# Kernel optimization log

Hardware: AMD Instinct MI355X
Metric: run time of the kernel (lower is better)

The kernel has to match this reference:

```python
import jax, jax.numpy as jnp
from jax import lax

D_MODEL = 1024
BATCH = 8
SEQ = 2048
DEPTH = 4
DEC_BATCH = 128
DEC_SEQ = 8
PAST_LEN = 16384

MIX_WIDTH = D_MODEL // 2
HEAD_SIZE = 64
N_HEADS = MIX_WIDTH // HEAD_SIZE
D_DECAY_LORA = 64
D_AAA_LORA = 64
D_MV_LORA = 32
D_GATE_LORA = 128
POOL_WIDTH = D_MODEL // 2
POOL_WINDOWS = (2, 4, 8, 16)
N_POOL_GROUPS = len(POOL_WINDOWS)
POOL_GROUP = POOL_WIDTH // N_POOL_GROUPS
POOL_BUF = max(POOL_WINDOWS) - 1
D_FF = 4 * D_MODEL
N_BRANCHES = 2
RWKV_COLS = 3 * MIX_WIDTH + D_DECAY_LORA + D_AAA_LORA + D_GATE_LORA
IN_COLS = RWKV_COLS + POOL_WIDTH + N_BRANCHES * D_MODEL
RWKV_SPLITS = (MIX_WIDTH, 2 * MIX_WIDTH, 3 * MIX_WIDTH,
               3 * MIX_WIDTH + D_DECAY_LORA, 3 * MIX_WIDTH + D_DECAY_LORA + D_AAA_LORA)
NORM_EPS = 1e-6
GN_EPS = 64e-5


V_NAMES = ("v0", "v1", "v2")


def rms_norm(x, g):
    xf = x.astype(jnp.float32)
    y = xf * lax.rsqrt(jnp.mean(xf * xf, axis=-1, keepdims=True) + NORM_EPS)
    return (y * g.astype(jnp.float32)).astype(x.dtype)


def ada_mod(c, w, b):
    m = jax.nn.silu(c) @ w + b
    shift, scale, gate = jnp.split(m, 3, axis=-1)
    return shift[:, None], scale[:, None], gate[:, None]


def wkv7_scan(state0, r, decay, k, v, kk, a):
    def step(S, inp):
        r_t, w_t, k_t, v_t, kk_t, a_t = inp
        sa = jnp.einsum("bhvk,bhk->bhv", S, -kk_t)
        S = (S * w_t[:, :, None, :]
             + sa[..., None] * (kk_t * a_t)[:, :, None, :]
             + v_t[..., None] * k_t[:, :, None, :])
        y = jnp.einsum("bhvk,bhk->bhv", S, r_t)
        return S, y
    xs = tuple(jnp.moveaxis(t, 1, 0) for t in (r, decay, k, v, kk, a))
    S, ys = lax.scan(step, state0, xs)
    return jnp.moveaxis(ys, 0, 1), S


def rwkv7_branch(pr, shift_prev, wkv_prev, v_first, lp):
    B, T, _ = pr.shape
    f32 = jnp.float32
    pr_prev = jnp.concatenate([shift_prev[:, None, :].astype(pr.dtype), pr[:, :-1]], axis=1)
    xl = pr + (pr_prev - pr) * lp["mu_shift"]
    r, k, v, xw, xa, xg = jnp.split(xl, RWKV_SPLITS, axis=-1)
    w_logit = (lp["w0"] + jnp.tanh(xw) @ lp["w2"]).astype(f32)
    decay = jnp.exp(-jnp.exp(-jax.nn.softplus(-w_logit) - 0.5))
    a = jax.nn.sigmoid(lp["a0"] + xa @ lp["a2"])
    g = jax.nn.sigmoid(xg) @ lp["g2"]
    if v_first is None:
        v_first = v
    else:
        v = v + (v_first - v) * jax.nn.sigmoid(lp["v0"] + (v @ lp["v1"]) @ lp["v2"])
    heads = lambda t: t.reshape(B, T, N_HEADS, HEAD_SIZE).astype(f32)
    kk = heads(k * lp["k_k"])
    kk = kk * lax.rsqrt(jnp.sum(kk * kk, axis=-1, keepdims=True) + 1e-12)
    k = k * (1 + (a - 1) * lp["k_a"])
    rh, kh, vh, ah = heads(r), heads(k), heads(v), heads(a)
    y, wkv_new = wkv7_scan(wkv_prev.astype(f32), rh, heads(decay), kh, vh, kk, ah)
    mean = jnp.mean(y, axis=-1, keepdims=True)
    var = jnp.mean(jnp.square(y - mean), axis=-1, keepdims=True)
    y = ((y - mean) * lax.rsqrt(var + GN_EPS)).reshape(B, T, MIX_WIDTH)
    y = y * lp["ln_w"].astype(f32) + lp["ln_b"].astype(f32)
    bonus = jnp.sum(rh * kh * lp["r_k"].astype(f32), axis=-1, keepdims=True) * vh
    y = (y + bonus.reshape(B, T, MIX_WIDTH)).astype(pr.dtype) * g
    return y, pr[:, -1], wkv_new, v_first


def pool_branch(pp, pool_prev, pos0, lp):
    B, T, _ = pp.shape
    buf = jnp.concatenate([pool_prev.astype(pp.dtype), pp], axis=1)
    cs = jnp.pad(jnp.cumsum(buf.astype(jnp.float32), axis=1), ((0, 0), (1, 0), (0, 0)))
    pos = pos0 + jnp.arange(T, dtype=jnp.int32)
    hi = cs[:, POOL_BUF + 1:]
    means = []
    for gi, win in enumerate(POOL_WINDOWS):
        ch = slice(gi * POOL_GROUP, (gi + 1) * POOL_GROUP)
        lo = cs[:, POOL_BUF + 1 - win: POOL_BUF + 1 - win + T, ch]
        cnt = jnp.minimum(pos + 1, win).astype(jnp.float32)[None, :, None]
        means.append((hi[..., ch] - lo) / cnt)
    pooled = jnp.concatenate(means, axis=-1).astype(pp.dtype) - pp
    z = jnp.einsum("btgc,gcd->btgd", pooled.reshape(B, T, N_POOL_GROUPS, POOL_GROUP), lp["pool_w"])
    return z.reshape(B, T, POOL_WIDTH) * lp["pool_scale"], buf[:, -POOL_BUF:]


def trunk(x, c, shift0, pool0, wkv0, pos0, W):
    shifts, pools, wkvs = [], [], []
    v_first = None
    for l in range(DEPTH):
        lp = {name: arr[l] for name, arr in W.items() if name not in V_NAMES}
        if l > 0:
            lp.update({name: W[name][l - 1] for name in V_NAMES})
        sh, sc, gt = ada_mod(c, lp["w_ada_mix"], lp["b_ada_mix"])
        h = rms_norm(x, lp["norm_mix"]) * (1 + sc) + sh
        P = h @ lp["w_in"]
        pr, pp, pg = jnp.split(P, [RWKV_COLS, RWKV_COLS + POOL_WIDTH], axis=-1)
        o_r, s_shift, s_wkv, v_first = rwkv7_branch(pr, shift0[l], wkv0[l], v_first, lp)
        o_p, s_pool = pool_branch(pp, pool0[l], pos0, lp)
        g_r, g_p = jnp.split(jax.nn.sigmoid(pg), 2, axis=-1)
        merged = g_r * (o_r @ lp["w_br_rwkv"]) + g_p * (o_p @ lp["w_br_pool"])
        x = x + gt * (merged @ lp["w_out"])
        sh, sc, gt = ada_mod(c, lp["w_ada_mlp"], lp["b_ada_mlp"])
        h = rms_norm(x, lp["norm_mlp"]) * (1 + sc) + sh
        x = x + gt * (jnp.square(jax.nn.relu(h @ lp["w_ff1"])) @ lp["w_ff2"])
        shifts.append(s_shift)
        pools.append(s_pool)
        wkvs.append(s_wkv)
    y = rms_norm(x, W["norm_final"])
    return y, jnp.stack(shifts), jnp.stack(pools), jnp.stack(wkvs)


def setup_inputs(seed: int = 0) -> dict:
    key = jax.random.key(seed)
    ks = iter(jax.random.split(key, 48))
    nrm = lambda shape, s: jax.random.normal(next(ks), shape, jnp.float32) * s
    uni = lambda shape, lo, hi: jax.random.uniform(next(ks), shape, jnp.float32, lo, hi)
    L, D, M = DEPTH, D_MODEL, MIX_WIDTH
    return {
        "x_prompt": nrm((BATCH, SEQ, D), 1.0),
        "x_sample": nrm((DEC_BATCH, DEC_SEQ, D), 1.0),
        "state_shift": nrm((L, DEC_BATCH, RWKV_COLS), 1.0),
        "state_pool": nrm((L, DEC_BATCH, POOL_BUF, POOL_WIDTH), 1.0),
        "state_wkv": nrm((L, DEC_BATCH, N_HEADS, HEAD_SIZE, HEAD_SIZE), 0.3),
        "c_prompt": nrm((BATCH, D), 1.0),
        "c_sample": nrm((DEC_BATCH, D), 1.0),
        "w_ada_mix": nrm((L, D, 3 * D), 0.5 * D ** -0.5),
        "b_ada_mix": nrm((L, 3 * D), 0.02),
        "norm_mix": 1.0 + nrm((L, D), 0.1),
        "w_in": nrm((L, D, IN_COLS), D ** -0.5),
        "mu_shift": uni((L, RWKV_COLS), 0.0, 1.0),
        "w0": uni((L, M), -6.0, 0.0),
        "w2": nrm((L, D_DECAY_LORA, M), 0.1),
        "a0": nrm((L, M), 0.1),
        "a2": nrm((L, D_AAA_LORA, M), D_AAA_LORA ** -0.5),
        "g2": nrm((L, D_GATE_LORA, M), D_GATE_LORA ** -0.5),
        "v0": nrm((L - 1, M), 0.1),
        "v1": nrm((L - 1, M, D_MV_LORA), M ** -0.5),
        "v2": nrm((L - 1, D_MV_LORA, M), D_MV_LORA ** -0.5),
        "k_k": 0.85 + nrm((L, M), 0.05),
        "k_a": 1.0 + nrm((L, M), 0.1),
        "r_k": nrm((L, N_HEADS, HEAD_SIZE), 0.1),
        "ln_w": 1.0 + nrm((L, M), 0.1),
        "ln_b": nrm((L, M), 0.01),
        "pool_w": nrm((L, N_POOL_GROUPS, POOL_GROUP, POOL_GROUP), POOL_GROUP ** -0.5),
        "pool_scale": 1.0 + nrm((L, POOL_WIDTH), 0.1),
        "w_br_rwkv": nrm((L, M, D), M ** -0.5),
        "w_br_pool": nrm((L, POOL_WIDTH, D), POOL_WIDTH ** -0.5),
        "w_out": nrm((L, D, D), D ** -0.5),
        "w_ada_mlp": nrm((L, D, 3 * D), 0.5 * D ** -0.5),
        "b_ada_mlp": nrm((L, 3 * D), 0.02),
        "norm_mlp": 1.0 + nrm((L, D), 0.1),
        "w_ff1": nrm((L, D, D_FF), D ** -0.5),
        "w_ff2": nrm((L, D_FF, D), D_FF ** -0.5),
        "norm_final": 1.0 + nrm((D,), 0.1),
    }


def reference(x_prompt, x_sample, state_shift, state_pool, state_wkv, c_prompt, c_sample,
              w_ada_mix, b_ada_mix, norm_mix, w_in, mu_shift, w0, w2, a0, a2, g2, v0, v1, v2,
              k_k, k_a, r_k, ln_w, ln_b, pool_w, pool_scale, w_br_rwkv, w_br_pool, w_out,
              w_ada_mlp, b_ada_mlp, norm_mlp, w_ff1, w_ff2, norm_final):
    W = {
        "w_ada_mix": w_ada_mix, "b_ada_mix": b_ada_mix, "norm_mix": norm_mix, "w_in": w_in,
        "mu_shift": mu_shift, "w0": w0, "w2": w2, "a0": a0, "a2": a2, "g2": g2,
        "v0": v0, "v1": v1, "v2": v2, "k_k": k_k, "k_a": k_a, "r_k": r_k,
        "ln_w": ln_w, "ln_b": ln_b, "pool_w": pool_w, "pool_scale": pool_scale,
        "w_br_rwkv": w_br_rwkv, "w_br_pool": w_br_pool, "w_out": w_out,
        "w_ada_mlp": w_ada_mlp, "b_ada_mlp": b_ada_mlp, "norm_mlp": norm_mlp,
        "w_ff1": w_ff1, "w_ff2": w_ff2, "norm_final": norm_final,
    }
    Bp = x_prompt.shape[0]
    shift0 = jnp.zeros((DEPTH, Bp, RWKV_COLS), x_prompt.dtype)
    pool0 = jnp.zeros((DEPTH, Bp, POOL_BUF, POOL_WIDTH), x_prompt.dtype)
    wkv0 = jnp.zeros((DEPTH, Bp, N_HEADS, HEAD_SIZE, HEAD_SIZE), jnp.float32)
    y_prompt, shift_p, pool_p, wkv_p = trunk(x_prompt, c_prompt, shift0, pool0, wkv0, 0, W)
    y_sample, shift_s, pool_s, wkv_s = trunk(x_sample, c_sample, state_shift, state_pool,
                                             state_wkv, PAST_LEN, W)
    return (y_prompt, y_sample, shift_p, pool_p, wkv_p, shift_s, pool_s, wkv_s)
```

## Files before the change

### kernel.hip

```cpp
#include <hip/hip_runtime.h>
#include <cstdio>
#include <cstdint>

#ifndef PROBE_DUP
#define PROBE_DUP -1
#endif
#define DUPN(k) ((args.dup == (k)) ? 2 : 1)
#ifndef MK_ONE_LAUNCH
#define MK_ONE_LAUNCH 1
#endif

#define GAS __attribute__((address_space(1)))
#define LAS __attribute__((address_space(3)))
typedef unsigned short bf16;
typedef unsigned v4u __attribute__((ext_vector_type(4)));
typedef unsigned v2u __attribute__((ext_vector_type(2)));
typedef float f32x4 __attribute__((ext_vector_type(4)));
typedef float f32x2 __attribute__((ext_vector_type(2)));
typedef short bf16x8 __attribute__((ext_vector_type(8)));

constexpr int D = 1024, DEPTH = 4, NSEQ_P = 8, T_P = 2048, NSEQ_S = 128, T_S = 8;
constexpr int MP = NSEQ_P * T_P, MS = NSEQ_S * T_S, M = MP + MS;
constexpr int NSEQ = NSEQ_P + NSEQ_S;
constexpr int MIX = 512, HS = 64, NH = 8, POOLW = 512, PGRP = 128, PBUF = 15, DFF = 4096;
// ... 17 lines not shown
constexpr size_t WS_WBR = 25 * MiB;
constexpr size_t WS_WOUT = 27 * MiB;
constexpr size_t WS_WFF1 = 29 * MiB;
constexpr size_t WS_WFF2 = 37 * MiB;
constexpr size_t WS_WSM = 45 * MiB;
constexpr size_t SM_LORA = 0, SM_POOL = 786432, SM_V12 = 1310720;
constexpr size_t WS_H = 48 * MiB;
constexpr size_t WS_P = 82 * MiB;
constexpr size_t WS_R = 227 * MiB, WS_K2 = 244 * MiB, WS_V = 261 * MiB, WS_KK = 278 * MiB, WS_B = 295 * MiB;
constexpr size_t WS_W = 312 * MiB;
constexpr size_t WS_ORP = 346 * MiB;
constexpr size_t WS_G = 380 * MiB;
constexpr size_t WS_VF = 397 * MiB;
constexpr size_t WS_Y = 414 * MiB;
constexpr size_t WS_POOLED = 414 * MiB, WS_XA = 431 * MiB;
constexpr size_t WS_END = 451 * MiB;

constexpr int CW_BAR = 4096;

constexpr int RING_BYTES = 131072, LDSCTL_OFF = RING_BYTES, MISC_OFF = LDSCTL_OFF + 320, LDS_BYTES = 147456;

typedef __bf16 bf16x2_t __attribute__((ext_vector_type(2)));
__device__ __forceinline__ unsigned cvt_pk_bf16(float lo, float hi) { f32x2 v = {lo, hi}; bf16x2_t b = __builtin_convertvector(v, bf16x2_t); return __builtin_bit_cast(unsigned, b); }
__device__ __forceinline__ float bf_lo(unsigned u) { return __builtin_bit_cast(float, u << 16); }
__device__ __forceinline__ float bf_hi(unsigned u) { return __builtin_bit_cast(float, u & 0xffff0000u); }
__device__ __forceinline__ float sigmoidf_(float x) { return 1.0f / (1.0f + __expf(-x)); }
__device__ __forceinline__ float tanhf_(float x) { return 1.0f - 2.0f / (1.0f + __expf(2.0f * x)); }
template <int CTRL> __device__ __forceinline__ float dpp_f(float x) { return __builtin_bit_cast(float, __builtin_amdgcn_update_dpp(0, __builtin_bit_cast(int, x), CTRL, 0xF, 0xF, true)); }
__device__ __forceinline__ float row16_sum(float x) { x += dpp_f<0xB1>(x); x += dpp_f<0x4E>(x); x += dpp_f<0x141>(x); x += dpp_f<0x140>(x); return x; }
__device__ __forceinline__ float row8_sum(float x) { x += dpp_f<0xB1>(x); x += dpp_f<0x4E>(x); x += dpp_f<0x141>(x); return x; }
__device__ __forceinline__ float wave_sum(float v) {
    v = row16_sum(v);
    const float a = __builtin_bit_cast(float, __builtin_amdgcn_readlane(__builtin_bit_cast(int, v), 0)), b = __builtin_bit_cast(float, __builtin_amdgcn_readlane(__builtin_bit_cast(int, v), 16)),
                c = __builtin_bit_cast(float, __builtin_amdgcn_readlane(__builtin_bit_cast(int, v), 32)), d = __builtin_bit_cast(float, __builtin_amdgcn_readlane(__builtin_bit_cast(int, v), 48));
    return (a + b) + (c + d);
// ... 416 lines not shown
            const unsigned tg = og / nx;
            if (og + 1u == (tg + 1u) * nx) xb_add(&bar[XB_TOPGEN], 1u);
            else XB_SPIN(xb_ld(&bar[XB_TOPGEN]) == tg, bar);
            __builtin_amdgcn_fence(__ATOMIC_ACQUIRE, "agent");
            xb_add(&bar[XB_XGEN(b.x)], 1u);
            asm volatile("s_waitcnt vmcnt(0)" ::: "memory");
        } else {
            XB_SPIN(xb_ld(&bar[XB_XGEN(b.x)]) == gen, bar);
            __builtin_amdgcn_fence(__ATOMIC_ACQUIRE, "agent");
            asm volatile("s_waitcnt vmcnt(0)" ::: "memory");
        }
    }
    __syncthreads();
}

struct Args { const float* in[N_IN]; float* out; unsigned char* ws; int ph_lo, ph_hi, dup, pad; };

__device__ __forceinline__ void transpose_item(const float* W, int N, bf16* WT, int ldt, int item, LAS float* scr, int lane) {
    const int nblk = N / 32, kb = item / nblk, nb = item % nblk, k0 = 64 * kb, n0 = 32 * nb;
#pragma unroll 8
    for (int i = 0; i < 32; ++i) { const int kk = 2 * i + (lane >> 5); scr[kk * 33 + (lane & 31)] = W[(size_t)(k0 + kk) * N + n0 + (lane & 31)]; }
    LDS_WAIT(); asm volatile("" ::: "memory");
    const int c = lane & 7;
#pragma unroll
    for (int j = 0; j < 4; ++j) { const int n = (lane >> 3) + 8 * j; const LAS float* s = scr + (8 * c) * 33 + n;
        v4u o; o.x = cvt_pk_bf16(s[0 * 33], s[1 * 33]); o.y = cvt_pk_bf16(s[2 * 33], s[3 * 33]); o.z = cvt_pk_bf16(s[4 * 33], s[5 * 33]); o.w = cvt_pk_bf16(s[6 * 33], s[7 * 33]);
        *(v4u*)(WT + (size_t)(n0 + n) * ldt + k0 + 8 * c) = o; }
    LDS_WAIT(); asm volatile("" ::: "memory");
}

// ... 198 lines not shown
            }
        }
        SEAM(ph); ++ph;
        if (IN(ph)) for (int rep_ = 0; rep_ < DUPN(13); ++rep_) { PH_PTRS();
            { pg8::Gemm g{XA, WLORA_T, M, 1536, 256}; pg8::StaticOrder S; S.init(M, 1536, G, (int)blockIdx.x);
              EpiLora E{0, Wd, H + (size_t)M * MIX, K2b, KKb, Bb, Gb, ARG(I_W0) + (size_t)l * MIX, ARG(I_A0) + (size_t)l * MIX, ARG(I_KA) + (size_t)l * MIX};
              pg8::gemm_phase<EpiLora, pg8::StaticOrder, true, true>(lds, g, S, E, wave_u); }
            { pg8::Gemm g{POOLED, WPOOL_T, M, 512, 512}; pg8::StaticOrder S; S.init(M, 512, G, (int)((blockIdx.x + 104) % G));
              EpiPool E{0, ORP, ARG(I_POOLS) + (size_t)l * POOLW};
              pg8::gemm_phase<EpiPool, pg8::StaticOrder, true, true>(lds, g, S, E, wave_u); }
            if (l > 0) { pg8::Gemm g{H, V12_T, M, 512, 512}; pg8::StaticOrder S; S.init(M, 512, G, (int)((blockIdx.x + 224) % G));
              EpiVmix E{0, H, Vb, VF, ARG(I_V0) + (size_t)(l - 1) * MIX};
              pg8::gemm_phase<EpiVmix, pg8::StaticOrder, true, true>(lds, g, S, E, wave_u); }
        }
        SEAM(ph); ++ph;
        if (IN(ph)) for (int rep_ = 0; rep_ < DUPN(3); ++rep_) { PH_PTRS(); PH_IDS();
            constexpr int SB_F = 5 * 1024 + 256 + 4096;
            LAS float* lbase = (LAS float*)lds;
            constexpr int NITEM = NSEQ * NH * 4;
            const bool is_ld = wave >= 4;
            const int rl = lane >> 4, kq = lane & 15, lrow = (wave & 3) * 4 + rl;
            const int j = tid - 256, js = j >> 4, jk = (j & 15) * 4, jr = j & 15;
            for (int item = blockIdx.x; item < NITEM; item += G) {
                const int seq = item >> 5, hh = (item >> 2) & 7, qtr = item & 3;
                const int T = seq < NSEQ_P ? T_P : T_S, mbase = seq < NSEQ_P ? seq * T_P : MP + (seq - NSEQ_P) * T_S;
                const int CH = T < 16 ? T : 16, nch = T / CH;
                const int vg = 16 * qtr + lrow;
                f32x4 S = (f32x4){0.f, 0.f, 0.f, 0.f};
                if (!is_ld && seq >= NSEQ_P) S = *(const f32x4*)(ARG(I_SWKV) + ((((size_t)l * NSEQ_S + (seq - NSEQ_P)) * NH + hh) * HS + vg) * HS + 4 * kq);
                f32x4 pw = (f32x4){0.f, 0.f, 0.f, 0.f}; v2u pkk = (v2u){0u, 0u}, pb = pkk, pk = pkk, pr = pkk; unsigned short pv = 0;
                const bool sact = is_ld && js < CH;
#define SCAN_LOAD(c0) do { if (sact) { const size_t mm = (size_t)(mbase + (c0) + js) * MIX + 64 * hh; pw = *(const f32x4*)(Wd + mm + jk); pkk = *(const v2u*)(KKb + mm + jk); pb = *(const v2u*)(Bb + mm + jk); \
                    pk = *(const v2u*)(K2b + mm + jk); pr = *(const v2u*)(Rb + mm + jk); pv = Vb[mm + 16 * qtr + jr]; } } while (0)
#define SCAN_STORE(bf) do { if (sact) { LAS float* b_ = lbase + (bf) * SB_F; *(LAS f32x4*)(b_ + js * 64 + jk) = pw; *(LAS f32x4*)(b_ + 1024 + js * 64 + jk) = (f32x4){bf_lo(pkk.x), bf_hi(pkk.x), bf_lo(pkk.y), bf_hi(pkk.y)}; \
                    *(LAS f32x4*)(b_ + 2048 + js * 64 + jk) = (f32x4){-bf_lo(pb.x), -bf_hi(pb.x), -bf_lo(pb.y), -bf_hi(pb.y)}; *(LAS f32x4*)(b_ + 3072 + js * 64 + jk) = (f32x4){bf_lo(pk.x), bf_hi(pk.x), bf_lo(pk.y), bf_hi(pk.y)}; \
                    *(LAS f32x4*)(b_ + 4096 + js * 64 + jk) = (f32x4){bf_lo(pr.x), bf_hi(pr.x), bf_lo(pr.y), bf_hi(pr.y)}; b_[5120 + js * 16 + jr] = bf_lo((unsigned)pv); } } while (0)
#define SCAN_YOUT(bf, c0) do { if (sact) { const LAS float* y_ = lbase + (bf) * SB_F + 5376 + js * 256 + jr * 16; const f32x4 a_ = *(const LAS f32x4*)y_, b2_ = *(const LAS f32x4*)(y_ + 4), c_ = *(const LAS f32x4*)(y_ + 8), d_ = *(const LAS f32x4*)(y_ + 12); \
                    const f32x4 t_ = (a_ + b2_) + (c_ + d_); Y[(size_t)(mbase + (c0) + js) * MIX + 64 * hh + 16 * qtr + jr] = (t_[0] + t_[1]) + (t_[2] + t_[3]); } } while (0)
                SCAN_LOAD(0);
                SCAN_STORE(0);
                if (nch > 1) SCAN_LOAD(CH);
                __syncthreads();
                for (int ch = 0; ch < nch; ++ch) {
                    const int bf = ch & 1;
                    if (is_ld) {
                        if (ch + 1 < nch) SCAN_STORE(bf ^ 1);
                        if (ch + 2 < nch) SCAN_LOAD((ch + 2) * CH);
                        if (ch > 0) SCAN_YOUT(bf ^ 1, (ch - 1) * CH);
                    } else {
                        const LAS float* b_ = lbase + bf * SB_F;
                        LAS float* yp_ = lbase + bf * SB_F + 5376 + lrow * 16 + kq;
                        f32x2 Slo = __builtin_shufflevector(S, S, 0, 1), Shi = __builtin_shufflevector(S, S, 2, 3);
#define SCAN_CP(X, s2) { const f32x2 vv2 = (f32x2){vv##X, vv##X}; \
                                f32x2 dp = Slo * __builtin_shufflevector(kk4##X, kk4##X, 0, 1); dp = Shi * __builtin_shufflevector(kk4##X, kk4##X, 2, 3) + dp; \
                                const float sa = row16_sum(dp[0] + dp[1]); \
                                const f32x2 sa2 = (f32x2){sa, sa}; \
                                f32x2 tlo = Slo * __builtin_shufflevector(w4##X, w4##X, 0, 1), thi = Shi * __builtin_shufflevector(w4##X, w4##X, 2, 3); \
                                tlo = vv2 * __builtin_shufflevector(k4##X, k4##X, 0, 1) + tlo; thi = vv2 * __builtin_shufflevector(k4##X, k4##X, 2, 3) + thi; \
                                Slo = sa2 * __builtin_shufflevector(nb4##X, nb4##X, 0, 1) + tlo; Shi = sa2 * __builtin_shufflevector(nb4##X, nb4##X, 2, 3) + thi; \
                                f32x2 yp = Slo * __builtin_shufflevector(r4##X, r4##X, 0, 1); yp = Shi * __builtin_shufflevector(r4##X, r4##X, 2, 3) + yp; \
                                yv[s2] = yp[0] + yp[1]; }
#define SCAN_ALD(X, s) asm volatile("ds_read_b128 %0, %6 offset:%8\n\tds_read_b128 %1, %6 offset:%9\n\tds_read_b128 %2, %6 offset:%10\n\tds_read_b128 %3, %6 offset:%11\n\tds_read_b128 %4, %6 offset:%12\n\tds_read_b32 %5, %7 offset:%13" \
                                : "=&v"(w4##X), "=&v"(kk4##X), "=&v"(nb4##X), "=&v"(k4##X), "=&v"(r4##X), "=&v"(vv##X) : "v"(a4_), "v"(av_), "n"((s) * 256), "n"(4096 + (s) * 256), "n"(8192 + (s) * 256), "n"(12288 + (s) * 256), "n"(16384 + (s) * 256), "n"(20480 + (s) * 64)); \
                                __builtin_amdgcn_sched_barrier(0);
#define SCAN_AW(X) __builtin_amdgcn_sched_barrier(0); asm volatile("s_waitcnt lgkmcnt(0)" : "+v"(w4##X), "+v"(kk4##X), "+v"(nb4##X), "+v"(k4##X), "+v"(r4##X), "+v"(vv##X)); __builtin_amdgcn_sched_barrier(0);
#define SCAN_PAIR(s) SCAN_ALD(B, (s) + 1) SCAN_CP(A, s) SCAN_AW(B) SCAN_ALD(A, (s) + 2) SCAN_CP(B, (s) + 1) SCAN_AW(A)
                        float yv[16];
                        if (CH == 16) {
                            const unsigned a4_ = (unsigned)(unsigned long long)(b_ + 4 * kq), av_ = (unsigned)(unsigned long long)(b_ + lrow);
                            f32x4 w4A, kk4A, nb4A, k4A, r4A, w4B, kk4B, nb4B, k4B, r4B; float vvA, vvB;
                            SCAN_ALD(A, 0) SCAN_AW(A)
                            SCAN_PAIR(0) SCAN_PAIR(2) SCAN_PAIR(4) SCAN_PAIR(6) SCAN_PAIR(8) SCAN_PAIR(10) SCAN_PAIR(12)
                            SCAN_ALD(B, 15) SCAN_CP(A, 14) SCAN_AW(B) SCAN_CP(B, 15)
#pragma unroll
                            for (int s2 = 0; s2 < 16; ++s2) yp_[s2 * 256] = yv[s2];
                        } else {
#pragma unroll
                            for (int s2 = 0; s2 < 8; ++s2) {
                                const f32x4 w4Z = *(const LAS f32x4*)(b_ + s2 * 64 + 4 * kq), kk4Z = *(const LAS f32x4*)(b_ + 1024 + s2 * 64 + 4 * kq), nb4Z = *(const LAS f32x4*)(b_ + 2048 + s2 * 64 + 4 * kq),
                                            k4Z = *(const LAS f32x4*)(b_ + 3072 + s2 * 64 + 4 * kq), r4Z = *(const LAS f32x4*)(b_ + 4096 + s2 * 64 + 4 * kq); const float vvZ = b_[5120 + s2 * 16 + lrow];
                                SCAN_CP(Z, s2) }
#pragma unroll
                            for (int s2 = 0; s2 < 8; ++s2) yp_[s2 * 256] = yv[s2];
                        }
#undef SCAN_ALD
#undef SCAN_AW
#undef SCAN_CP
#undef SCAN_PAIR
                        S = (f32x4){Slo[0], Slo[1], Shi[0], Shi[1]};
                    }
                    __syncthreads();
                }
                if (is_ld) SCAN_YOUT((nch - 1) & 1, (nch - 1) * CH);
                else { float* so = seq < NSEQ_P ? out + O_WKP + ((((size_t)l * NSEQ_P + seq) * NH + hh) * HS + vg) * HS + 4 * kq
                                                : out + O_WKS + ((((size_t)l * NSEQ_S + (seq - NSEQ_P)) * NH + hh) * HS + vg) * HS + 4 * kq;
                    *(f32x4*)so = S; }
                __syncthreads();
            }
#undef SCAN_LOAD
#undef SCAN_STORE
#undef SCAN_YOUT
        }
        SEAM(ph); ++ph;
        if (IN(ph)) for (int rep_ = 0; rep_ < DUPN(4); ++rep_) { PH_PTRS(); PH_IDS();
            const float* lnw = ARG(I_LNW) + (size_t)l * MIX; const float* lnb = ARG(I_LNB) + (size_t)l * MIX; const float* rk = ARG(I_RK) + (size_t)l * MIX;
            const int c = 8 * lane;
            for (int m = gw; m < M; m += NGW) {
                const f32x4 y0 = *(const f32x4*)(Y + (size_t)m * MIX + c), y1 = *(const f32x4*)(Y + (size_t)m * MIX + c + 4);
                float y[8] = {y0[0], y0[1], y0[2], y0[3], y1[0], y1[1], y1[2], y1[3]};
                float s = 0.f;
#pragma unroll
                for (int i = 0; i < 8; ++i) s += y[i];
                s = row8_sum(s);
                const float mean = s * (1.0f / 64.0f); float q2 = 0.f;
#pragma unroll
                for (int i = 0; i < 8; ++i) { y[i] -= mean; q2 += y[i] * y[i]; }
                q2 = row8_sum(q2);
                const float rstd = 1.0f / sqrtf(q2 * (1.0f / 64.0f) + 64e-5f);
                const v4u ru = *(const v4u*)(Rb + (size_t)m * MIX + c), ku = *(const v4u*)(K2b + (size_t)m * MIX + c), vu = *(const v4u*)(Vb + (size_t)m * MIX + c), gu = *(const v4u*)(Gb + (size_t)m * MIX + c);
                const float rr[8] = {bf_lo(ru.x), bf_hi(ru.x), bf_lo(ru.y), bf_hi(ru.y), bf_lo(ru.z), bf_hi(ru.z), bf_lo(ru.w), bf_hi(ru.w)};
                const float kk[8] = {bf_lo(ku.x), bf_hi(ku.x), bf_lo(ku.y), bf_hi(ku.y), bf_lo(ku.z), bf_hi(ku.z), bf_lo(ku.w), bf_hi(ku.w)};
                const float vv[8] = {bf_lo(vu.x), bf_hi(vu.x), bf_lo(vu.y), bf_hi(vu.y), bf_lo(vu.z), bf_hi(vu.z), bf_lo(vu.w), bf_hi(vu.w)};
                const float gg[8] = {bf_lo(gu.x), bf_hi(gu.x), bf_lo(gu.y), bf_hi(gu.y), bf_lo(gu.z), bf_hi(gu.z), bf_lo(gu.w), bf_hi(gu.w)};
// ... 59 lines not shown
        const float* nw = ARG(I_NORMF);
        for (int m = gw; m < M; m += NGW) {
            float* xr = X + (size_t)m * D;
            f32x4 v[4]; float s = 0.f;
#pragma unroll
            for (int j = 0; j < 4; ++j) { v[j] = *(const f32x4*)(xr + 4 * lane + 256 * j); s += (v[j][0] * v[j][0] + v[j][1] * v[j][1]) + (v[j][2] * v[j][2] + v[j][3] * v[j][3]); }
            const float rstd = 1.0f / sqrtf(wave_sum(s) * (1.0f / D) + 1e-6f);
#pragma unroll
            for (int j = 0; j < 4; ++j) { const int c = 4 * lane + 256 * j; const f32x4 g = *(const f32x4*)(nw + c); *(f32x4*)(xr + c) = v[j] * rstd * g; }
        }
    }
#undef IN
#undef SEAM
}

constexpr int N_PHASES = 2 + DEPTH * 11 + 1;

extern "C" void kernel_launch(void* const* d_in, const int* in_sizes, int n_in, void* d_out, int out_size, void* d_ws, size_t ws_size, hipStream_t stream) {
    static int grid = 0;
    if (grid == 0) {
        if (n_in != N_IN || (size_t)out_size != O_END || ws_size < WS_END) { fprintf(stderr, "kernel_launch: shape mismatch n_in %d out %d ws %zu\n", n_in, out_size, ws_size); grid = -1; return; }
        int dev = 0, cus = 0, per_cu = 0;
        if (hipGetDevice(&dev) != hipSuccess || hipDeviceGetAttribute(&cus, hipDeviceAttributeMultiprocessorCount, dev) != hipSuccess) { grid = -1; return; }
        if (hipFuncSetAttribute((const void*)mk_fwd, hipFuncAttributeMaxDynamicSharedMemorySize, LDS_BYTES) != hipSuccess) { fprintf(stderr, "kernel_launch: hipFuncSetAttribute failed\n"); grid = -1; return; }
        if (hipOccupancyMaxActiveBlocksPerMultiprocessor(&per_cu, (const void*)mk_fwd, NTHR, LDS_BYTES) != hipSuccess || per_cu < 1) { fprintf(stderr, "kernel_launch: occupancy query says %d\n", per_cu); per_cu = 1; }
        (void)hipGetLastError();
        grid = cus * (per_cu < 1 ? per_cu : 1);
    }
    if (grid < 0) return;
    (void)hipMemsetAsync((char*)d_ws + WS_CTL, 0, CTL_ZERO_BYTES, stream);
    Args a{};
// ... 12 lines not shown
```

Measured before the change: 4.866 ms.

## Replace prompt RWKV-7 sequential scan with chunked MFMA formulation across heads

Adds a new per-layer phase that precomputes, for each 16-token chunk of every prompt head, WY-style chunk matrices (decay-scaled keys, inverse of the lower-triangular delta-rule system via repeated squaring, intra-chunk outputs) using bf16 MFMA, and stores them to workspace. The scan phase then assigns one block per prompt (sequence, head). Each block streams those chunk units into an LDS ring with global_load_lds and applies inter-chunk state updates with MFMA, replacing the per-token scalar scan. Decode sequences keep a specialised 8-token scan path with double buffering. This trades the serial per-token recurrence for tensor-core chunk math, at the cost of an extra phase and grid barrier, more workspace, a larger LDS ring, and bf16 rounding in the intermediate matrices.

```diff
diff --git a/kernel.hip b/kernel.hip
--- a/kernel.hip
+++ b/kernel.hip
@@ -55,11 +55,14 @@
 constexpr size_t WS_VF = 397 * MiB;
 constexpr size_t WS_Y = 414 * MiB;
 constexpr size_t WS_POOLED = 414 * MiB, WS_XA = 431 * MiB;
-constexpr size_t WS_END = 451 * MiB;
+constexpr size_t CHK_UNIT = 12544;
+constexpr int CHK_NA = 2842, CHK_NB = 2674, CHK_NC = 2256;
+constexpr size_t WS_CHKC = 451 * MiB;
+constexpr size_t WS_END = 478 * MiB;
 
 constexpr int CW_BAR = 4096;
 
-constexpr int RING_BYTES = 131072, LDSCTL_OFF = RING_BYTES, MISC_OFF = LDSCTL_OFF + 320, LDS_BYTES = 147456;
+constexpr int RING_BYTES = 155648, LDSCTL_OFF = RING_BYTES, MISC_OFF = LDSCTL_OFF + 320, LDS_BYTES = 157696;
 
 typedef __bf16 bf16x2_t __attribute__((ext_vector_type(2)));
 __device__ __forceinline__ unsigned cvt_pk_bf16(float lo, float hi) { f32x2 v = {lo, hi}; bf16x2_t b = __builtin_convertvector(v, bf16x2_t); return __builtin_bit_cast(unsigned, b); }
@@ -506,6 +509,20 @@
     __syncthreads();
 }
 
+__device__ __forceinline__ bf16x8 cl_frag(const f32x4 c) { v4u u; u.x = cvt_pk_bf16(c[0], c[1]); u.y = cvt_pk_bf16(c[2], c[3]); u.z = 0u; u.w = 0u; return __builtin_bit_cast(bf16x8, u); }
+__device__ __forceinline__ bf16x8 cl2_frag(const f32x4 a, const f32x4 b) { v4u u; u.x = cvt_pk_bf16(a[0], a[1]); u.y = cvt_pk_bf16(a[2], a[3]); u.z = cvt_pk_bf16(b[0], b[1]); u.w = cvt_pk_bf16(b[2], b[3]); return __builtin_bit_cast(bf16x8, u); }
+__device__ __forceinline__ bf16x8 sel_frag(int c, int ks, int n, int q) {
+    const int js = 16 * c + n - 32 * ks - 8 * q, d = js >> 1; const unsigned val = 0x3F80u << (16 * (js & 1));
+    v4u u; u.x = d == 0 ? val : 0u; u.y = d == 1 ? val : 0u; u.z = d == 2 ? val : 0u; u.w = d == 3 ? val : 0u; return __builtin_bit_cast(bf16x8, u);
+}
+__device__ __forceinline__ unsigned char* chk_unit_ptr(unsigned char* ws, int u) {
+    if (u < CHK_NA) return ws + WS_H + (size_t)u * CHK_UNIT;
+    u -= CHK_NA; if (u < CHK_NB) return ws + WS_Y + (size_t)u * CHK_UNIT;
+    u -= CHK_NB; if (u < CHK_NC) return ws + WS_CHKC + (size_t)u * CHK_UNIT;
+    u -= CHK_NC; return ws + WS_WIN + (size_t)u * CHK_UNIT;
+}
+#define F4Z ((f32x4){0.f, 0.f, 0.f, 0.f})
+
 struct Args { const float* in[N_IN]; float* out; unsigned char* ws; int ph_lo, ph_hi, dup, pad; };
 
 __device__ __forceinline__ void transpose_item(const float* W, int N, bf16* WT, int ldt, int item, LAS float* scr, int lane) {
@@ -734,43 +751,171 @@
               pg8::gemm_phase<EpiVmix, pg8::StaticOrder, true, true>(lds, g, S, E, wave_u); }
         }
         SEAM(ph); ++ph;
+        if (IN(ph)) for (int rep_ = 0; rep_ < DUPN(14); ++rep_) { PH_PTRS(); PH_IDS();
+            for (int u = gw; u < NSEQ_P * NH * (T_P / 16); u += NGW) {
+                const int ln = lane_fresh(), n = ln & 15, q = ln >> 4;
+                const int seq = u >> 10, hd = (u >> 7) & 7, chn = u & 127;
+                const size_t o0 = (size_t)(seq * T_P + chn * 16 + n) * MIX + 64 * hd + 8 * q;
+                unsigned char* ub = chk_unit_ptr(ws, u);
+                bf16x8 At[2], Rt[2], Bt[2], Kt[2], Bh[2], Kh[2], Vf[2];
+#pragma unroll
+                for (int ks = 0; ks < 2; ++ks) { const size_t o = o0 + 32 * ks;
+                    const f32x4 w0_ = *(const f32x4*)(Wd + o), w1_ = *(const f32x4*)(Wd + o + 4);
+                    float kk[8], bb[8], kx[8], rr[8]; unpack8(*(const v4u*)(KKb + o), kk); unpack8(*(const v4u*)(Bb + o), bb); unpack8(*(const v4u*)(K2b + o), kx); unpack8(*(const v4u*)(Rb + o), rr);
+                    Vf[ks] = *(const bf16x8*)(Vb + o);
+                    float a_[8], r_[8], b_[8], k_[8], bh_[8], kh_[8], gm[8];
+#pragma unroll
+                    for (int j = 0; j < 8; ++j) { const float lw = __logf(j < 4 ? w0_[j & 3] : w1_[j & 3]);
+                        float L = lw; L += dpp_f<0x111>(L); L += dpp_f<0x112>(L); L += dpp_f<0x114>(L); L += dpp_f<0x118>(L);
+                        const float Lp = dpp_f<0x111>(L), Le = row16_sum(lw);
+                        const float eP = __expf(Lp), eC = __expf(L), eI = __expf(-L), eE = __expf(Le - L);
+                        a_[j] = -kk[j] * eP; r_[j] = rr[j] * eC; b_[j] = bb[j] * eI; k_[j] = kx[j] * eI; bh_[j] = bb[j] * eE; kh_[j] = kx[j] * eE; gm[j] = __expf(Le); }
+                    At[ks] = pack8(a_); Rt[ks] = pack8(r_); Bt[ks] = pack8(b_); Kt[ks] = pack8(k_); Bh[ks] = pack8(bh_); Kh[ks] = pack8(kh_);
+                    if (n == 0) { *(f32x4*)(ub + 12288 + (32 * ks + 8 * q) * 4) = (f32x4){gm[0], gm[1], gm[2], gm[3]}; *(f32x4*)(ub + 12288 + (32 * ks + 8 * q + 4) * 4) = (f32x4){gm[4], gm[5], gm[6], gm[7]}; } }
+                __builtin_amdgcn_sched_barrier(0);
+                f32x4 Aab_cl = F4Z, Aab_op = F4Z, Aak_op = F4Z, Arb_op = F4Z, Ark_op = F4Z;
+#pragma unroll
+                for (int ks = 0; ks < 2; ++ks) { Aab_cl = MFMA16(At[ks], Bt[ks], Aab_cl); Aab_op = MFMA16(Bt[ks], At[ks], Aab_op); Aak_op = MFMA16(Kt[ks], At[ks], Aak_op);
+                    Arb_op = MFMA16(Bt[ks], Rt[ks], Arb_op); Ark_op = MFMA16(Kt[ks], Rt[ks], Ark_op); }
+#pragma unroll
+                for (int r = 0; r < 4; ++r) { const int e = 4 * q + r;
+                    if (!(n < e)) Aab_cl[r] = 0.f;
+                    if (!(e < n)) { Aab_op[r] = 0.f; Aak_op[r] = 0.f; }
+                    if (!(e <= n)) { Arb_op[r] = 0.f; Ark_op[r] = 0.f; } }
+                f32x4 Zw[4], Zu[4], Vc[4];
+#pragma unroll
+                for (int c = 0; c < 4; ++c) { const bf16x8 s0 = sel_frag(c, 0, n, q), s1 = sel_frag(c, 1, n, q);
+                    Zw[c] = MFMA16(At[1], s1, MFMA16(At[0], s0, F4Z)); Vc[c] = MFMA16(Vf[1], s1, MFMA16(Vf[0], s0, F4Z)); }
+#pragma unroll
+                for (int p = 0; p < 2; ++p) { f32x4 t0, t1;
+                    { const bf16x8 s0 = sel_frag(2 * p, 0, n, q), s1 = sel_frag(2 * p, 1, n, q), s2 = sel_frag(2 * p + 1, 0, n, q), s3 = sel_frag(2 * p + 1, 1, n, q);
+                      t0 = MFMA16(Bh[1], s1, MFMA16(Bh[0], s0, F4Z)); t1 = MFMA16(Bh[1], s3, MFMA16(Bh[0], s2, F4Z)); *(bf16x8*)(ub + (2 + p) * 1024 + ln * 16) = cl2_frag(t0, t1);
+                      t0 = MFMA16(Kh[1], s1, MFMA16(Kh[0], s0, F4Z)); t1 = MFMA16(Kh[1], s3, MFMA16(Kh[0], s2, F4Z)); *(bf16x8*)(ub + (4 + p) * 1024 + ln * 16) = cl2_frag(t0, t1); } }
+                { const bf16x8 ak = cl_frag(Aak_op);
+#pragma unroll
+                  for (int vt = 0; vt < 4; ++vt) Zu[vt] = MFMA16(ak, cl_frag(Vc[vt]), F4Z); }
+                { f32x4 P1o = Aab_op, P1c = Aab_cl;
+                  const f32x4 P2o = MFMA16(cl_frag(P1c), cl_frag(P1o), F4Z), P2c = MFMA16(cl_frag(P1o), cl_frag(P1c), F4Z);
+                  const f32x4 P4o = MFMA16(cl_frag(P2c), cl_frag(P2o), F4Z), P4c = MFMA16(cl_frag(P2o), cl_frag(P2c), F4Z);
+                  const f32x4 P8o = MFMA16(cl_frag(P4c), cl_frag(P4o), F4Z);
+                  const bf16x8 f8 = cl_frag(P8o), f4 = cl_frag(P4o), f2 = cl_frag(P2o), f1 = cl_frag(P1o);
+#pragma unroll
+                  for (int c = 0; c < 4; ++c) { Zw[c] = MFMA16(f8, cl_frag(Zw[c]), Zw[c]); Zu[c] = MFMA16(f8, cl_frag(Zu[c]), Zu[c]); }
+#pragma unroll
+                  for (int c = 0; c < 4; ++c) { Zw[c] = MFMA16(f4, cl_frag(Zw[c]), Zw[c]); Zu[c] = MFMA16(f4, cl_frag(Zu[c]), Zu[c]); }
+#pragma unroll
+                  for (int c = 0; c < 4; ++c) { Zw[c] = MFMA16(f2, cl_frag(Zw[c]), Zw[c]); Zu[c] = MFMA16(f2, cl_frag(Zu[c]), Zu[c]); }
+#pragma unroll
+                  for (int c = 0; c < 4; ++c) { Zw[c] = MFMA16(f1, cl_frag(Zw[c]), Zw[c]); Zu[c] = MFMA16(f1, cl_frag(Zu[c]), Zu[c]); } }
+                *(bf16x8*)(ub + 0 * 1024 + ln * 16) = cl2_frag(Zw[0], Zw[1]); *(bf16x8*)(ub + 1 * 1024 + ln * 16) = cl2_frag(Zw[2], Zw[3]);
+                *(bf16x8*)(ub + 6 * 1024 + ln * 16) = cl2_frag(Zu[0], Zu[1]); *(bf16x8*)(ub + 7 * 1024 + ln * 16) = cl2_frag(Zu[2], Zu[3]);
+                { const bf16x8 rb = cl_frag(Arb_op); f32x4 qT[4];
+#pragma unroll
+                  for (int c = 0; c < 4; ++c) qT[c] = MFMA16(cl_frag(Zw[c]), rb, MFMA16(sel_frag(c, 1, n, q), Rt[1], MFMA16(sel_frag(c, 0, n, q), Rt[0], F4Z)));
+                  *(bf16x8*)(ub + 8 * 1024 + ln * 16) = cl2_frag(qT[0], qT[1]); *(bf16x8*)(ub + 9 * 1024 + ln * 16) = cl2_frag(qT[2], qT[3]); }
+                { const bf16x8 rbk = cl2_frag(Arb_op, Ark_op); f32x4 y0[4];
+#pragma unroll
+                  for (int vt = 0; vt < 4; ++vt) y0[vt] = MFMA16(rbk, cl2_frag(Zu[vt], Vc[vt]), F4Z);
+                  *(bf16x8*)(ub + 10 * 1024 + ln * 16) = cl2_frag(y0[0], y0[1]); *(bf16x8*)(ub + 11 * 1024 + ln * 16) = cl2_frag(y0[2], y0[3]); }
+            }
+        }
+        SEAM(ph); ++ph;
+#define S2_PROMPT_HEAD() do { \
+            const int seq = (int)blockIdx.x >> 3, hd = (int)blockIdx.x & 7, ln = lane_fresh(), n = ln & 15, q = ln >> 4; \
+            constexpr int RD = 9, RAW = 14592, READY_OFF = RD * RAW, READY = 8192, NCH = T_P / 16; \
+            const int ubase = (seq * NH + hd) * NCH; const int mb = seq * T_P; \
+            if (wave >= 4) { const int hh = wave - 4; \
+                _Pragma("unroll") for (int c_ = 0; c_ < RD - 1; ++c_) S2_ISSUE(c_); \
+                if (hh < 3) asm volatile("s_waitcnt vmcnt(24)" ::: "memory"); else asm volatile("s_waitcnt vmcnt(18)" ::: "memory");        \
+                __builtin_amdgcn_s_barrier(); \
+                S2_BUILD(0); asm volatile("s_waitcnt lgkmcnt(0)" ::: "memory"); __builtin_amdgcn_s_barrier(); \
+                for (int c = 0; c < NCH; ++c) { \
+                    if (c + RD - 1 < NCH) S2_ISSUE(c + RD - 1); \
+                    if (c + 1 < NCH) S2_BUILD(c + 1); \
+                      \
+                    if (c + RD - 1 < NCH) { if (hh < 3) asm volatile("s_waitcnt vmcnt(24) lgkmcnt(0)" ::: "memory"); else asm volatile("s_waitcnt vmcnt(18) lgkmcnt(0)" ::: "memory"); } \
+                    else asm volatile("s_waitcnt vmcnt(0) lgkmcnt(0)" ::: "memory"); \
+                    __builtin_amdgcn_s_barrier(); } \
+            } else { const int vq = wave; \
+                f32x4 S0 = F4Z, S1 = F4Z, S2_ = F4Z, S3 = F4Z; \
+                __builtin_amdgcn_s_barrier(); __builtin_amdgcn_s_barrier(); \
+                float* yg = Wd + (size_t)mb * MIX + 64 * hd + 16 * vq + n;                       \
+                const bf16x8 sl0 = sel_frag(vq, 0, n, q), sl1 = sel_frag(vq, 1, n, q); \
+                for (int c = 0; c < NCH; ++c) { \
+                    const LAS unsigned char* raw = lds + (c % RD) * RAW; const LAS unsigned char* rdy = lds + READY_OFF + (c & 1) * READY; \
+                    const bf16x8 sf0 = cl2_frag(S0, S1), sf1 = cl2_frag(S2_, S3); \
+                      \
+                    const f32x4 vc_ = MFMA16(*(const LAS bf16x8*)(raw + 13 * 1024 + ln * 16), sl1, MFMA16(*(const LAS bf16x8*)(raw + 12 * 1024 + ln * 16), sl0, F4Z)); \
+                    const v2u u0h = *(const LAS v2u*)(raw + (6 + (vq >> 1)) * 1024 + ln * 16 + 8 * (vq & 1)); \
+                    v4u uv; uv.x = u0h.x; uv.y = u0h.y; uv.z = cvt_pk_bf16(vc_[0], vc_[1]); uv.w = cvt_pk_bf16(vc_[2], vc_[3]); const bf16x8 uvf = __builtin_bit_cast(bf16x8, uv); \
+                    const v4u b01 = *(const LAS v4u*)(raw + 2 * 1024 + ln * 16), b23 = *(const LAS v4u*)(raw + 3 * 1024 + ln * 16), k01 = *(const LAS v4u*)(raw + 4 * 1024 + ln * 16), k23 = *(const LAS v4u*)(raw + 5 * 1024 + ln * 16); \
+                    v4u bk; bk.x = b01.x; bk.y = b01.y; bk.z = k01.x; bk.w = k01.y; const f32x4 n0_ = MFMA16(__builtin_bit_cast(bf16x8, bk), uvf, F4Z); \
+                    bk.x = b01.z; bk.y = b01.w; bk.z = k01.z; bk.w = k01.w; const f32x4 n1_ = MFMA16(__builtin_bit_cast(bf16x8, bk), uvf, F4Z); \
+                    bk.x = b23.x; bk.y = b23.y; bk.z = k23.x; bk.w = k23.y; const f32x4 n2_ = MFMA16(__builtin_bit_cast(bf16x8, bk), uvf, F4Z); \
+                    bk.x = b23.z; bk.y = b23.w; bk.z = k23.z; bk.w = k23.w; const f32x4 n3_ = MFMA16(__builtin_bit_cast(bf16x8, bk), uvf, F4Z); \
+                    { const v2u yu = *(const LAS v2u*)(raw + (10 + (vq >> 1)) * 1024 + ln * 16 + 8 * (vq & 1)); f32x4 ya = (f32x4){bf_lo(yu.x), bf_hi(yu.x), bf_lo(yu.y), bf_hi(yu.y)}; \
+                      ya = MFMA16(*(const LAS bf16x8*)(raw + 8 * 1024 + ln * 16), sf0, ya); ya = MFMA16(*(const LAS bf16x8*)(raw + 9 * 1024 + ln * 16), sf1, ya); \
+                      _Pragma("unroll") for (int r = 0; r < 4; ++r) yg[(size_t)(c * 16 + 4 * q + r) * MIX] = ya[r]; } \
+                    const LAS float* gm = (const LAS float*)(raw + 14336); \
+                    S2_UPD(S0, 0, n0_); S2_UPD(S1, 1, n1_); S2_UPD(S2_, 2, n2_); S2_UPD(S3, 3, n3_); \
+                    asm volatile("s_waitcnt lgkmcnt(0)" ::: "memory"); __builtin_amdgcn_s_barrier(); } \
+                float* so = out + O_WKP + ((((size_t)l * NSEQ_P + seq) * NH + hd) * HS + 16 * vq + n) * HS + 4 * q; \
+                *(f32x4*)so = S0; *(f32x4*)(so + 16) = S1; *(f32x4*)(so + 32) = S2_; *(f32x4*)(so + 48) = S3; \
+            } \
+            __syncthreads(); } while (0)
+#define S2_ISSUE(c) do { const unsigned char* ub_ = chk_unit_ptr(ws, ubase + (c)); LAS unsigned char* slot_ = lds + ((c) % RD) * RAW; \
+            _Pragma("unroll") for (int p_ = 0; p_ < 3; ++p_) __builtin_amdgcn_global_load_lds((const unsigned*)(ub_ + (hh + 4 * p_) * 1024 + ln * 16), (LAS unsigned*)(slot_ + (hh + 4 * p_) * 1024), 16, 0, 0); \
+            if (hh < 2) __builtin_amdgcn_global_load_lds((const unsigned*)(Vb + (size_t)(mb + (c) * 16 + n) * MIX + 64 * hd + 32 * hh + 8 * q), (LAS unsigned*)(slot_ + (12 + hh) * 1024), 16, 0, 0); \
+            if (hh == 2) __builtin_amdgcn_global_load_lds((const unsigned*)(ub_ + 12288 + ln * 4), (LAS unsigned*)(slot_ + 14336), 4, 0, 0); } while (0)
+#define S2_BUILD(c) do { const LAS unsigned char* raw_ = lds + ((c) % RD) * RAW; LAS unsigned char* rdy_ = lds + READY_OFF + ((c) & 1) * READY; \
+            const v4u w01 = *(const LAS v4u*)(raw_ + 0 * 1024 + ln * 16), w23 = *(const LAS v4u*)(raw_ + 1 * 1024 + ln * 16); \
+            const v2u bhh = *(const LAS v2u*)(raw_ + (2 + (hh >> 1)) * 1024 + ln * 16 + 8 * (hh & 1)); \
+            v4u bhf; bhf.x = bhh.x; bhf.y = bhh.y; bhf.z = 0u; bhf.w = 0u; const bf16x8 bh_ = __builtin_bit_cast(bf16x8, bhf); \
+            v4u t_; t_.z = 0u; t_.w = 0u; \
+            t_.x = w01.x; t_.y = w01.y; const f32x4 m0_ = MFMA16(__builtin_bit_cast(bf16x8, t_), bh_, F4Z); t_.x = w01.z; t_.y = w01.w; const f32x4 m1_ = MFMA16(__builtin_bit_cast(bf16x8, t_), bh_, F4Z); \
+            t_.x = w23.x; t_.y = w23.y; const f32x4 m2_ = MFMA16(__builtin_bit_cast(bf16x8, t_), bh_, F4Z); t_.x = w23.z; t_.y = w23.w; const f32x4 m3_ = MFMA16(__builtin_bit_cast(bf16x8, t_), bh_, F4Z); \
+            *(LAS bf16x8*)(rdy_ + (hh * 2 + 0) * 1024 + ln * 16) = cl2_frag(m0_, m1_); *(LAS bf16x8*)(rdy_ + (hh * 2 + 1) * 1024 + ln * 16) = cl2_frag(m2_, m3_); } while (0)
+#define S2_UPD(SV, tile, NT) do { const f32x4 g4_ = *(const LAS f32x4*)(gm + 16 * (tile) + 4 * q); f32x4 c0_ = g4_ * SV + NT; \
+            c0_ = MFMA16(*(const LAS bf16x8*)(rdy + ((tile) * 2 + 0) * 1024 + ln * 16), sf0, c0_); c0_ = MFMA16(*(const LAS bf16x8*)(rdy + ((tile) * 2 + 1) * 1024 + ln * 16), sf1, c0_); SV = c0_; } while (0)
         if (IN(ph)) for (int rep_ = 0; rep_ < DUPN(3); ++rep_) { PH_PTRS(); PH_IDS();
-            constexpr int SB_F = 5 * 1024 + 256 + 4096;
+            if ((int)blockIdx.x < NSEQ_P * NH) { S2_PROMPT_HEAD(); }
+            else {
+            constexpr int SB_F = 5 * 512 + 128 + 2048;
+            constexpr int O_KK = 512, O_NB = 1024, O_K = 1536, O_R = 2048, O_V = 2560, O_Y = 2688;
             LAS float* lbase = (LAS float*)lds;
-            constexpr int NITEM = NSEQ * NH * 4;
+            const int first = (int)blockIdx.x - NSEQ_P * NH, stride = G - NSEQ_P * NH, NIT = NSEQ_S * NH * 4;
+            const int nit = first < NIT ? (NIT - first + stride - 1) / stride : 0;
             const bool is_ld = wave >= 4;
             const int rl = lane >> 4, kq = lane & 15, lrow = (wave & 3) * 4 + rl;
             const int j = tid - 256, js = j >> 4, jk = (j & 15) * 4, jr = j & 15;
-            for (int item = blockIdx.x; item < NITEM; item += G) {
-                const int seq = item >> 5, hh = (item >> 2) & 7, qtr = item & 3;
-                const int T = seq < NSEQ_P ? T_P : T_S, mbase = seq < NSEQ_P ? seq * T_P : MP + (seq - NSEQ_P) * T_S;
-                const int CH = T < 16 ? T : 16, nch = T / CH;
-                const int vg = 16 * qtr + lrow;
-                f32x4 S = (f32x4){0.f, 0.f, 0.f, 0.f};
-                if (!is_ld && seq >= NSEQ_P) S = *(const f32x4*)(ARG(I_SWKV) + ((((size_t)l * NSEQ_S + (seq - NSEQ_P)) * NH + hh) * HS + vg) * HS + 4 * kq);
-                f32x4 pw = (f32x4){0.f, 0.f, 0.f, 0.f}; v2u pkk = (v2u){0u, 0u}, pb = pkk, pk = pkk, pr = pkk; unsigned short pv = 0;
-                const bool sact = is_ld && js < CH;
-#define SCAN_LOAD(c0) do { if (sact) { const size_t mm = (size_t)(mbase + (c0) + js) * MIX + 64 * hh; pw = *(const f32x4*)(Wd + mm + jk); pkk = *(const v2u*)(KKb + mm + jk); pb = *(const v2u*)(Bb + mm + jk); \
-                    pk = *(const v2u*)(K2b + mm + jk); pr = *(const v2u*)(Rb + mm + jk); pv = Vb[mm + 16 * qtr + jr]; } } while (0)
-#define SCAN_STORE(bf) do { if (sact) { LAS float* b_ = lbase + (bf) * SB_F; *(LAS f32x4*)(b_ + js * 64 + jk) = pw; *(LAS f32x4*)(b_ + 1024 + js * 64 + jk) = (f32x4){bf_lo(pkk.x), bf_hi(pkk.x), bf_lo(pkk.y), bf_hi(pkk.y)}; \
-                    *(LAS f32x4*)(b_ + 2048 + js * 64 + jk) = (f32x4){-bf_lo(pb.x), -bf_hi(pb.x), -bf_lo(pb.y), -bf_hi(pb.y)}; *(LAS f32x4*)(b_ + 3072 + js * 64 + jk) = (f32x4){bf_lo(pk.x), bf_hi(pk.x), bf_lo(pk.y), bf_hi(pk.y)}; \
-                    *(LAS f32x4*)(b_ + 4096 + js * 64 + jk) = (f32x4){bf_lo(pr.x), bf_hi(pr.x), bf_lo(pr.y), bf_hi(pr.y)}; b_[5120 + js * 16 + jr] = bf_lo((unsigned)pv); } } while (0)
-#define SCAN_YOUT(bf, c0) do { if (sact) { const LAS float* y_ = lbase + (bf) * SB_F + 5376 + js * 256 + jr * 16; const f32x4 a_ = *(const LAS f32x4*)y_, b2_ = *(const LAS f32x4*)(y_ + 4), c_ = *(const LAS f32x4*)(y_ + 8), d_ = *(const LAS f32x4*)(y_ + 12); \
-                    const f32x4 t_ = (a_ + b2_) + (c_ + d_); Y[(size_t)(mbase + (c0) + js) * MIX + 64 * hh + 16 * qtr + jr] = (t_[0] + t_[1]) + (t_[2] + t_[3]); } } while (0)
-                SCAN_LOAD(0);
-                SCAN_STORE(0);
-                if (nch > 1) SCAN_LOAD(CH);
-                __syncthreads();
-                for (int ch = 0; ch < nch; ++ch) {
-                    const int bf = ch & 1;
-                    if (is_ld) {
-                        if (ch + 1 < nch) SCAN_STORE(bf ^ 1);
-                        if (ch + 2 < nch) SCAN_LOAD((ch + 2) * CH);
-                        if (ch > 0) SCAN_YOUT(bf ^ 1, (ch - 1) * CH);
-                    } else {
-                        const LAS float* b_ = lbase + bf * SB_F;
-                        LAS float* yp_ = lbase + bf * SB_F + 5376 + lrow * 16 + kq;
-                        f32x2 Slo = __builtin_shufflevector(S, S, 0, 1), Shi = __builtin_shufflevector(S, S, 2, 3);
+            const bool sact = is_ld && js < T_S;
+            f32x4 pw = F4Z; v2u pkk = (v2u){0u, 0u}, pb = pkk, pk = pkk, pr = pkk; unsigned short pv = 0;
+#define IT_B(k) ((first + (k) * stride) >> 5)
+#define IT_H(k) (((first + (k) * stride) >> 2) & 7)
+#define IT_Q(k) ((first + (k) * stride) & 3)
+#define SM_LOAD(k) do { if (sact) { const size_t mm = (size_t)(MP + IT_B(k) * T_S + js) * MIX + 64 * IT_H(k); pw = *(const f32x4*)(Wd + mm + jk); pkk = *(const v2u*)(KKb + mm + jk); pb = *(const v2u*)(Bb + mm + jk); \
+                pk = *(const v2u*)(K2b + mm + jk); pr = *(const v2u*)(Rb + mm + jk); pv = Vb[mm + 16 * IT_Q(k) + jr]; } } while (0)
+#define SM_STORE(bf) do { if (sact) { LAS float* b_ = lbase + (bf) * SB_F; *(LAS f32x4*)(b_ + js * 64 + jk) = pw; *(LAS f32x4*)(b_ + O_KK + js * 64 + jk) = (f32x4){bf_lo(pkk.x), bf_hi(pkk.x), bf_lo(pkk.y), bf_hi(pkk.y)}; \
+                *(LAS f32x4*)(b_ + O_NB + js * 64 + jk) = (f32x4){-bf_lo(pb.x), -bf_hi(pb.x), -bf_lo(pb.y), -bf_hi(pb.y)}; *(LAS f32x4*)(b_ + O_K + js * 64 + jk) = (f32x4){bf_lo(pk.x), bf_hi(pk.x), bf_lo(pk.y), bf_hi(pk.y)}; \
+                *(LAS f32x4*)(b_ + O_R + js * 64 + jk) = (f32x4){bf_lo(pr.x), bf_hi(pr.x), bf_lo(pr.y), bf_hi(pr.y)}; b_[O_V + js * 16 + jr] = bf_lo((unsigned)pv); } } while (0)
+#define SM_YOUT(bf, k) do { if (sact) { const LAS float* y_ = lbase + (bf) * SB_F + O_Y + js * 256 + jr * 16; const f32x4 a_ = *(const LAS f32x4*)y_, b2_ = *(const LAS f32x4*)(y_ + 4), c_ = *(const LAS f32x4*)(y_ + 8), d_ = *(const LAS f32x4*)(y_ + 12); \
+                const f32x4 t_ = (a_ + b2_) + (c_ + d_); Y[(size_t)(MP + IT_B(k) * T_S + js) * MIX + 64 * IT_H(k) + 16 * IT_Q(k) + jr] = (t_[0] + t_[1]) + (t_[2] + t_[3]); } } while (0)
+#define SM_STATE(k) (ARG(I_SWKV) + ((((size_t)l * NSEQ_S + IT_B(k)) * NH + IT_H(k)) * HS + 16 * IT_Q(k) + lrow) * HS + 4 * kq)
+            f32x4 Snext = F4Z;
+            if (nit > 0) { SM_LOAD(0); SM_STORE(0); if (nit > 1) SM_LOAD(1); if (!is_ld) Snext = *(const f32x4*)SM_STATE(0); }
+            __syncthreads();
+            for (int k = 0; k < nit; ++k) {
+                const int bf = k & 1;
+                if (is_ld) {
+                    if (k + 1 < nit) SM_STORE(bf ^ 1);
+                    if (k + 2 < nit) SM_LOAD(k + 2);
+                    if (k > 0) SM_YOUT(bf ^ 1, k - 1);
+                } else {
+                    f32x4 S = Snext;
+                    if (k + 1 < nit) Snext = *(const f32x4*)SM_STATE(k + 1);
+                    const LAS float* b_ = lbase + bf * SB_F;
+                    LAS float* yp_ = lbase + bf * SB_F + O_Y + lrow * 16 + kq;
+                    f32x2 Slo = __builtin_shufflevector(S, S, 0, 1), Shi = __builtin_shufflevector(S, S, 2, 3);
 #define SCAN_CP(X, s2) { const f32x2 vv2 = (f32x2){vv##X, vv##X}; \
                                 f32x2 dp = Slo * __builtin_shufflevector(kk4##X, kk4##X, 0, 1); dp = Shi * __builtin_shufflevector(kk4##X, kk4##X, 2, 3) + dp; \
                                 const float sa = row16_sum(dp[0] + dp[1]); \
@@ -781,52 +926,45 @@
                                 f32x2 yp = Slo * __builtin_shufflevector(r4##X, r4##X, 0, 1); yp = Shi * __builtin_shufflevector(r4##X, r4##X, 2, 3) + yp; \
                                 yv[s2] = yp[0] + yp[1]; }
 #define SCAN_ALD(X, s) asm volatile("ds_read_b128 %0, %6 offset:%8\n\tds_read_b128 %1, %6 offset:%9\n\tds_read_b128 %2, %6 offset:%10\n\tds_read_b128 %3, %6 offset:%11\n\tds_read_b128 %4, %6 offset:%12\n\tds_read_b32 %5, %7 offset:%13" \
-                                : "=&v"(w4##X), "=&v"(kk4##X), "=&v"(nb4##X), "=&v"(k4##X), "=&v"(r4##X), "=&v"(vv##X) : "v"(a4_), "v"(av_), "n"((s) * 256), "n"(4096 + (s) * 256), "n"(8192 + (s) * 256), "n"(12288 + (s) * 256), "n"(16384 + (s) * 256), "n"(20480 + (s) * 64)); \
+                                : "=&v"(w4##X), "=&v"(kk4##X), "=&v"(nb4##X), "=&v"(k4##X), "=&v"(r4##X), "=&v"(vv##X) : "v"(a4_), "v"(av_), "n"((s) * 256), "n"(O_KK * 4 + (s) * 256), "n"(O_NB * 4 + (s) * 256), "n"(O_K * 4 + (s) * 256), "n"(O_R * 4 + (s) * 256), "n"(O_V * 4 + (s) * 64)); \
                                 __builtin_amdgcn_sched_barrier(0);
 #define SCAN_AW(X) __builtin_amdgcn_sched_barrier(0); asm volatile("s_waitcnt lgkmcnt(0)" : "+v"(w4##X), "+v"(kk4##X), "+v"(nb4##X), "+v"(k4##X), "+v"(r4##X), "+v"(vv##X)); __builtin_amdgcn_sched_barrier(0);
 #define SCAN_PAIR(s) SCAN_ALD(B, (s) + 1) SCAN_CP(A, s) SCAN_AW(B) SCAN_ALD(A, (s) + 2) SCAN_CP(B, (s) + 1) SCAN_AW(A)
-                        float yv[16];
-                        if (CH == 16) {
-                            const unsigned a4_ = (unsigned)(unsigned long long)(b_ + 4 * kq), av_ = (unsigned)(unsigned long long)(b_ + lrow);
-                            f32x4 w4A, kk4A, nb4A, k4A, r4A, w4B, kk4B, nb4B, k4B, r4B; float vvA, vvB;
-                            SCAN_ALD(A, 0) SCAN_AW(A)
-                            SCAN_PAIR(0) SCAN_PAIR(2) SCAN_PAIR(4) SCAN_PAIR(6) SCAN_PAIR(8) SCAN_PAIR(10) SCAN_PAIR(12)
-                            SCAN_ALD(B, 15) SCAN_CP(A, 14) SCAN_AW(B) SCAN_CP(B, 15)
-#pragma unroll
-                            for (int s2 = 0; s2 < 16; ++s2) yp_[s2 * 256] = yv[s2];
-                        } else {
-#pragma unroll
-                            for (int s2 = 0; s2 < 8; ++s2) {
-                                const f32x4 w4Z = *(const LAS f32x4*)(b_ + s2 * 64 + 4 * kq), kk4Z = *(const LAS f32x4*)(b_ + 1024 + s2 * 64 + 4 * kq), nb4Z = *(const LAS f32x4*)(b_ + 2048 + s2 * 64 + 4 * kq),
-                                            k4Z = *(const LAS f32x4*)(b_ + 3072 + s2 * 64 + 4 * kq), r4Z = *(const LAS f32x4*)(b_ + 4096 + s2 * 64 + 4 * kq); const float vvZ = b_[5120 + s2 * 16 + lrow];
-                                SCAN_CP(Z, s2) }
-#pragma unroll
-                            for (int s2 = 0; s2 < 8; ++s2) yp_[s2 * 256] = yv[s2];
-                        }
+                    float yv[8];
+                    { const unsigned a4_ = (unsigned)(unsigned long long)(b_ + 4 * kq), av_ = (unsigned)(unsigned long long)(b_ + lrow);
+                      f32x4 w4A, kk4A, nb4A, k4A, r4A, w4B, kk4B, nb4B, k4B, r4B; float vvA, vvB;
+                      SCAN_ALD(A, 0) SCAN_AW(A)
+                      SCAN_PAIR(0) SCAN_PAIR(2) SCAN_PAIR(4)
+                      SCAN_ALD(B, 7) SCAN_CP(A, 6) SCAN_AW(B) SCAN_CP(B, 7) }
+#pragma unroll
+                    for (int s2 = 0; s2 < 8; ++s2) yp_[s2 * 256] = yv[s2];
 #undef SCAN_ALD
 #undef SCAN_AW
 #undef SCAN_CP
 #undef SCAN_PAIR
-                        S = (f32x4){Slo[0], Slo[1], Shi[0], Shi[1]};
-                    }
-                    __syncthreads();
+                    S = (f32x4){Slo[0], Slo[1], Shi[0], Shi[1]};
+                    *(f32x4*)(out + O_WKS + ((((size_t)l * NSEQ_S + IT_B(k)) * NH + IT_H(k)) * HS + 16 * IT_Q(k) + lrow) * HS + 4 * kq) = S;
                 }
-                if (is_ld) SCAN_YOUT((nch - 1) & 1, (nch - 1) * CH);
-                else { float* so = seq < NSEQ_P ? out + O_WKP + ((((size_t)l * NSEQ_P + seq) * NH + hh) * HS + vg) * HS + 4 * kq
-                                                : out + O_WKS + ((((size_t)l * NSEQ_S + (seq - NSEQ_P)) * NH + hh) * HS + vg) * HS + 4 * kq;
-                    *(f32x4*)so = S; }
                 __syncthreads();
             }
-#undef SCAN_LOAD
-#undef SCAN_STORE
-#undef SCAN_YOUT
+            if (is_ld && nit > 0) SM_YOUT((nit - 1) & 1, nit - 1);
+            __syncthreads();
+#undef SM_LOAD
+#undef SM_STORE
+#undef SM_YOUT
+#undef SM_STATE
+#undef IT_B
+#undef IT_H
+#undef IT_Q
+            }
         }
         SEAM(ph); ++ph;
         if (IN(ph)) for (int rep_ = 0; rep_ < DUPN(4); ++rep_) { PH_PTRS(); PH_IDS();
             const float* lnw = ARG(I_LNW) + (size_t)l * MIX; const float* lnb = ARG(I_LNB) + (size_t)l * MIX; const float* rk = ARG(I_RK) + (size_t)l * MIX;
             const int c = 8 * lane;
             for (int m = gw; m < M; m += NGW) {
-                const f32x4 y0 = *(const f32x4*)(Y + (size_t)m * MIX + c), y1 = *(const f32x4*)(Y + (size_t)m * MIX + c + 4);
+                const float* ysrc = m < MP ? Wd : Y;
+                const f32x4 y0 = *(const f32x4*)(ysrc + (size_t)m * MIX + c), y1 = *(const f32x4*)(ysrc + (size_t)m * MIX + c + 4);
                 float y[8] = {y0[0], y0[1], y0[2], y0[3], y1[0], y1[1], y1[2], y1[3]};
                 float s = 0.f;
 #pragma unroll
@@ -916,7 +1054,7 @@
 #undef SEAM
 }
 
-constexpr int N_PHASES = 2 + DEPTH * 11 + 1;
+constexpr int N_PHASES = 2 + DEPTH * 12 + 1;
 
 extern "C" void kernel_launch(void* const* d_in, const int* in_sizes, int n_in, void* d_out, int out_size, void* d_ws, size_t ws_size, hipStream_t stream) {
     static int grid = 0;
```

After: 4.495 ms. 7.6% less time.
